# Kernel optimization log

Measured on AMD Instinct MI355X. Metric: run time of the kernel, lower is better.

## Reference

```python
"""Hybrid bidirectional encoder trunk (1 layer) applied to two request groups with shared weights.

Per layer: RMSNorm -> one combined input projection whose columns are partitioned into
  [MLA q-latent | MLA kv-latent | MLA shared rotary key | dilated-attention q,k,v (3 groups) |
   memory cross-attention q | 3 branch gates]
three parallel token-mixer branches (multi-head latent attention, LongNet dilated sliding-window
attention with T5 relative bias, cross-attention into 256 memory tokens), each projected to D_MODEL,
merged by per-channel sigmoid gates, one output projection, residual add; then RMSNorm -> squared-ReLU
MLP -> residual add.  Final RMSNorm.

Inputs:  x_prompt (BATCH, SEQ, D_MODEL), x_sample (DEC_BATCH, DEC_SEQ, D_MODEL),
         mem_prompt (BATCH, 256, D_MODEL), mem_sample (DEC_BATCH, 256, D_MODEL), weights.
Outputs: (y_prompt (BATCH, SEQ, D_MODEL), y_sample (DEC_BATCH, DEC_SEQ, D_MODEL)).
"""
import jax, jax.numpy as jnp
from jax import lax
import numpy as np

D_MODEL = 2048
BATCH = 2
SEQ = 8192
DEPTH = 1
DEC_BATCH = 8
DEC_SEQ = 4096

N_MEM = 256
MLA_HEADS = 12
Q_LORA = 512
KV_LORA = 512
QK_NOPE = 128
QK_ROPE = 64
V_HEAD = 128
ROPE_THETA = 10000.0
DIL_PAIRS = ((128, 1), (512, 4), (2048, 16))
DIL_GROUPS = 3
DIL_HEADS_PER_GROUP = 4
DIL_HEADS = DIL_GROUPS * DIL_HEADS_PER_GROUP
DIL_HEAD_DIM = 128
X_HEADS = 4
X_HEAD_DIM = 256
NUM_BUCKETS = 32
MAX_DISTANCE = 1024
D_FF = 4 * D_MODEL
N_BRANCH = 3
Q_BLOCK = 128
EPS = 1e-6
NEG_INF = -1e30

SPLIT_SIZES = (Q_LORA, KV_LORA, QK_ROPE, 3 * DIL_HEADS * DIL_HEAD_DIM, X_HEADS * X_HEAD_DIM, N_BRANCH * D_MODEL)
D_IN = Q_LORA + KV_LORA + QK_ROPE + 3 * DIL_HEADS * DIL_HEAD_DIM + X_HEADS * X_HEAD_DIM + N_BRANCH * D_MODEL


def rms_norm(x, g):
    x32 = x.astype(jnp.float32)
    y = x32 * lax.rsqrt(jnp.mean(x32 * x32, axis=-1, keepdims=True) + EPS)
    return (y * g.astype(jnp.float32)).astype(x.dtype)


def apply_rope(x, pos):
    half = QK_ROPE // 2
    inv = 1.0 / (ROPE_THETA ** (jnp.arange(half, dtype=jnp.float32) / half))
    ang = pos.astype(jnp.float32)[:, None] * inv[None, :]
    cos = jnp.cos(ang)[:, None, :]
    sin = jnp.sin(ang)[:, None, :]
    x32 = x.astype(jnp.float32)
    x1, x2 = x32[..., :half], x32[..., half:]
    return jnp.concatenate([x1 * cos - x2 * sin, x2 * cos + x1 * sin], axis=-1).astype(x.dtype)


def t5_bucket(rel):
    nb = NUM_BUCKETS // 2
    ret = (rel > 0).astype(np.int32) * nb
    n = np.abs(rel)
    max_exact = nb // 2
    large = max_exact + (np.log(np.maximum(n, 1) / max_exact) / np.log(MAX_DISTANCE / max_exact)
                         * (nb - max_exact)).astype(np.int32)
    large = np.minimum(large, nb - 1)
    return (ret + np.where(n < max_exact, n, large)).astype(np.int32)


def mla_attention(c_q, c_kv, k_rope, pos, g_qn, w_uq, g_kvn, w_ukv):
    B, S, _ = c_q.shape
    q = (rms_norm(c_q, g_qn) @ w_uq).reshape(B, S, MLA_HEADS, QK_NOPE + QK_ROPE)
    q = jnp.concatenate([q[..., :QK_NOPE], apply_rope(q[..., QK_NOPE:], pos)], axis=-1)
    kv = (rms_norm(c_kv, g_kvn) @ w_ukv).reshape(B, S, MLA_HEADS, QK_NOPE + V_HEAD)
    k_nope, v = kv[..., :QK_NOPE], kv[..., QK_NOPE:]
    k_pe = jnp.broadcast_to(apply_rope(k_rope[:, :, None, :], pos), (B, S, MLA_HEADS, QK_ROPE))
    k = jnp.concatenate([k_nope, k_pe], axis=-1)
    scale = (QK_NOPE + QK_ROPE) ** -0.5

    def block(q0):
        qb = lax.dynamic_slice_in_dim(q, q0, Q_BLOCK, axis=1)
        logits = jnp.einsum('bqhd,bkhd->bhqk', qb, k).astype(jnp.float32) * scale
        p = jax.nn.softmax(logits, axis=-1)
        return jnp.einsum('bhqk,bkhd->bqhd', p.astype(v.dtype), v)

    out = lax.map(block, jnp.arange(S // Q_BLOCK) * Q_BLOCK)
    return out.transpose(1, 0, 2, 3, 4).reshape(B, S, MLA_HEADS * V_HEAD)


def dilated_attention(q, k, v, rel_bias):
    B, S = q.shape[0], q.shape[1]
    scale = DIL_HEAD_DIM ** -0.5
    groups = []
    for g, (w, r) in enumerate(DIL_PAIRS):
        n_side = (w // 2) // r
        offs = np.arange(-n_side, n_side + 1, dtype=np.int32) * r
        pad = n_side * r
        kp = jnp.pad(k[:, :, g], ((0, 0), (pad, pad), (0, 0), (0, 0)))
        vp = jnp.pad(v[:, :, g], ((0, 0), (pad, pad), (0, 0), (0, 0)))
        bias = rel_bias[t5_bucket(offs)][:, g * DIL_HEADS_PER_GROUP:(g + 1) * DIL_HEADS_PER_GROUP].T
        groups.append((offs, pad, q[:, :, g], kp, vp, bias.astype(jnp.float32)))

    def block(q0):
        i = q0 + jnp.arange(Q_BLOCK)
        outs, lses = [], []
        for offs, pad, qg, kp, vp, bias in groups:
            kpos = i[:, None] + offs[None, :]
            kb = jnp.take(kp, kpos + pad, axis=1)
            vb = jnp.take(vp, kpos + pad, axis=1)
            qb = lax.dynamic_slice_in_dim(qg, q0, Q_BLOCK, axis=1)
            logits = jnp.einsum('bqhd,bqkhd->bhqk', qb, kb).astype(jnp.float32) * scale
            logits = logits + bias[None, :, None, :]
            valid = (kpos >= 0) & (kpos < S)
            logits = jnp.where(valid[None, None], logits, NEG_INF)
            m = jnp.max(logits, axis=-1, keepdims=True)
            p = jnp.exp(logits - m)
            s = jnp.sum(p, axis=-1, keepdims=True)
            outs.append(jnp.einsum('bhqk,bqkhd->bqhd', (p / s).astype(vb.dtype), vb))
            lses.append((m + jnp.log(s))[..., 0])
        alpha = jax.nn.softmax(jnp.stack(lses, axis=-1), axis=-1).transpose(0, 2, 1, 3)
        out = sum(alpha[..., gi, None].astype(outs[gi].dtype) * outs[gi] for gi in range(DIL_GROUPS))
        return out

    out = lax.map(block, jnp.arange(S // Q_BLOCK) * Q_BLOCK)
    return out.transpose(1, 0, 2, 3, 4).reshape(B, S, DIL_HEADS_PER_GROUP * DIL_HEAD_DIM)


def memory_cross_attention(q, mem_n, w_mkv):
    B, S = q.shape[0], q.shape[1]
    kv = (mem_n @ w_mkv).reshape(B, mem_n.shape[1], 2, X_HEADS, X_HEAD_DIM)
    k, v = kv[:, :, 0], kv[:, :, 1]
    logits = jnp.einsum('bshd,bmhd->bhsm', q, k).astype(jnp.float32) * (X_HEAD_DIM ** -0.5)
    p = jax.nn.softmax(logits, axis=-1)
    out = jnp.einsum('bhsm,bmhd->bshd', p.astype(v.dtype), v)
    return out.reshape(B, S, X_HEADS * X_HEAD_DIM)


def encoder_layer(x, mem, pos, rel_bias, g_attn, w_in, g_qn, w_uq, g_kvn, w_ukv, g_mem, w_mkv,
                  w_b_mla, w_b_dil, w_b_mem, w_out, g_mlp, w_up, w_down):
    B, S, _ = x.shape
    h = rms_norm(x, g_attn)
    proj = h @ w_in
    cuts = np.cumsum(SPLIT_SIZES)[:-1].tolist()
    c_q, c_kv, k_rope, dil_qkv, x_q, gate_logits = jnp.split(proj, cuts, axis=-1)

    o_mla = mla_attention(c_q, c_kv, k_rope, pos, g_qn, w_uq, g_kvn, w_ukv)
    dil = dil_qkv.reshape(B, S, 3, DIL_GROUPS, DIL_HEADS_PER_GROUP, DIL_HEAD_DIM)
    o_dil = dilated_attention(dil[:, :, 0], dil[:, :, 1], dil[:, :, 2], rel_bias)
    o_mem = memory_cross_attention(x_q.reshape(B, S, X_HEADS, X_HEAD_DIM), rms_norm(mem, g_mem), w_mkv)

    gates = jax.nn.sigmoid(gate_logits.astype(jnp.float32)).astype(x.dtype).reshape(B, S, N_BRANCH, D_MODEL)
    merged = (gates[:, :, 0] * (o_mla @ w_b_mla)
              + gates[:, :, 1] * (o_dil @ w_b_dil)
              + gates[:, :, 2] * (o_mem @ w_b_mem))
    x = x + merged @ w_out
    h = rms_norm(x, g_mlp)
    x = x + jnp.square(jax.nn.relu(h @ w_up)) @ w_down
    return x


def encoder_trunk(x, mem, rel_bias, g_attn, w_in, g_qn, w_uq, g_kvn, w_ukv, g_mem, w_mkv,
                  w_b_mla, w_b_dil, w_b_mem, w_out, g_mlp, w_up, w_down, g_final):
    pos = jnp.arange(x.shape[1])
    for l in range(DEPTH):
        x = encoder_layer(x, mem, pos, rel_bias, g_attn[l], w_in[l], g_qn[l], w_uq[l], g_kvn[l], w_ukv[l],
                          g_mem[l], w_mkv[l], w_b_mla[l], w_b_dil[l], w_b_mem[l], w_out[l],
                          g_mlp[l], w_up[l], w_down[l])
    return rms_norm(x, g_final)


def setup_inputs(seed: int = 0) -> dict:
    key = jax.random.key(seed)
    ks = jax.random.split(key, 32)
    f32 = jnp.float32

    def w(k, fan_in, shape):
        return jax.random.normal(k, shape, f32) * (fan_in ** -0.5)

    def gain(k, shape):
        return 1.0 + 0.02 * jax.random.normal(k, shape, f32)

    L = DEPTH
    return {
        "x_prompt": jax.random.normal(ks[0], (BATCH, SEQ, D_MODEL), f32),
        "x_sample": jax.random.normal(ks[1], (DEC_BATCH, DEC_SEQ, D_MODEL), f32),
        "mem_prompt": jax.random.normal(ks[2], (BATCH, N_MEM, D_MODEL), f32),
        "mem_sample": jax.random.normal(ks[3], (DEC_BATCH, N_MEM, D_MODEL), f32),
        "rel_bias": 0.5 * jax.random.normal(ks[4], (NUM_BUCKETS, DIL_HEADS), f32),
        "g_attn": gain(ks[5], (L, D_MODEL)),
        "w_in": w(ks[6], D_MODEL, (L, D_MODEL, D_IN)),
        "g_q_norm": gain(ks[7], (L, Q_LORA)),
        "w_uq": w(ks[8], Q_LORA, (L, Q_LORA, MLA_HEADS * (QK_NOPE + QK_ROPE))),
        "g_kv_norm": gain(ks[9], (L, KV_LORA)),
        "w_ukv": w(ks[10], KV_LORA, (L, KV_LORA, MLA_HEADS * (QK_NOPE + V_HEAD))),
        "g_mem": gain(ks[11], (L, D_MODEL)),
        "w_mem_kv": w(ks[12], D_MODEL, (L, D_MODEL, 2 * X_HEADS * X_HEAD_DIM)),
        "w_b_mla": w(ks[13], MLA_HEADS * V_HEAD, (L, MLA_HEADS * V_HEAD, D_MODEL)),
        "w_b_dil": w(ks[14], DIL_HEADS_PER_GROUP * DIL_HEAD_DIM, (L, DIL_HEADS_PER_GROUP * DIL_HEAD_DIM, D_MODEL)),
        "w_b_mem": w(ks[15], X_HEADS * X_HEAD_DIM, (L, X_HEADS * X_HEAD_DIM, D_MODEL)),
        "w_out": w(ks[16], D_MODEL, (L, D_MODEL, D_MODEL)),
        "g_mlp": gain(ks[17], (L, D_MODEL)),
        "w_up": w(ks[18], D_MODEL, (L, D_MODEL, D_FF)),
        "w_down": w(ks[19], D_FF, (L, D_FF, D_MODEL)),
        "g_final": gain(ks[20], (D_MODEL,)),
    }


def reference(x_prompt, x_sample, mem_prompt, mem_sample, rel_bias, g_attn, w_in, g_q_norm, w_uq,
              g_kv_norm, w_ukv, g_mem, w_mem_kv, w_b_mla, w_b_dil, w_b_mem, w_out, g_mlp, w_up, w_down,
              g_final):
    y_prompt = encoder_trunk(x_prompt, mem_prompt, rel_bias, g_attn, w_in, g_q_norm, w_uq, g_kv_norm, w_ukv,
                             g_mem, w_mem_kv, w_b_mla, w_b_dil, w_b_mem, w_out, g_mlp, w_up, w_down, g_final)
    y_sample = encoder_trunk(x_sample, mem_sample, rel_bias, g_attn, w_in, g_q_norm, w_uq, g_kv_norm, w_ukv,
                             g_mem, w_mem_kv, w_b_mla, w_b_dil, w_b_mem, w_out, g_mlp, w_up, w_down, g_final)
    return (y_prompt, y_sample)
```

## Files before the change

### kernel.hip

```cpp
#include <hip/hip_runtime.h>
#include <hip/hip_cooperative_groups.h>
#include <cstdio>
#include <cstdint>
#include <cmath>
namespace cg = cooperative_groups;
#ifndef PH
#define PH 0xffff
#endif
#ifndef DBL
#define DBL 0
#endif

#define LAS __attribute__((address_space(3)))
#define GAS __attribute__((address_space(1)))
typedef unsigned short bf16_t;
typedef short bf16x8 __attribute__((ext_vector_type(8)));
typedef short s16x4 __attribute__((ext_vector_type(4)));
typedef float f32x4 __attribute__((ext_vector_type(4)));
typedef float f32x2 __attribute__((ext_vector_type(2)));
typedef float f32x16 __attribute__((ext_vector_type(16)));
typedef unsigned u32x4 __attribute__((ext_vector_type(4)));
typedef unsigned u32x2 __attribute__((ext_vector_type(2)));

__device__ __forceinline__ float shx(float v, int lane, int mask) { return __int_as_float(__builtin_amdgcn_ds_bpermute((lane ^ mask) << 2, __float_as_int(v))); }
__device__ __forceinline__ int opaque_tid(int wv) { int l; asm volatile("v_mbcnt_lo_u32_b32 %0, -1, 0\n\tv_mbcnt_hi_u32_b32 %0, -1, %0" : "=v"(l)); return wv * 64 + l; }
constexpr int DM = 2048, MC = 8192, NCHUNK = 6, DFF = 8192;
constexpr int NPROJ = 13056;
constexpr int OFF_CQ = 0, OFF_CKV = 512, OFF_KR = 1024, OFF_DIL = 1280, OFF_XQ = 5888, OFF_GATE = 6912;
constexpr int NQ = 2304, NKV = 3072;
constexpr int NMEMROWS = 2560;
constexpr float EPS = 1e-6f;

constexpr size_t WS_CTL  = 0;
constexpr size_t WS_ROPE = 4096;
constexpr size_t WS_BIAS = WS_ROPE + (size_t)8192 * 32 * 8;
constexpr size_t WS_WIN  = WS_BIAS + 8192;
constexpr size_t WS_WUQ  = WS_WIN  + (size_t)NPROJ * 2048 * 2;
constexpr size_t WS_WUKV = WS_WUQ  + (size_t)NQ * 512 * 2;
constexpr size_t WS_WMKV = WS_WUKV + (size_t)NKV * 512 * 2;
constexpr size_t WS_WBM  = WS_WMKV + (size_t)2048 * 2048 * 2;
constexpr size_t WS_WBD  = WS_WBM  + (size_t)2048 * 1536 * 2;
constexpr size_t WS_WBX  = WS_WBD  + (size_t)2048 * 512 * 2;
constexpr size_t WS_WOUT = WS_WBX  + (size_t)2048 * 1024 * 2;
constexpr size_t WS_WUP  = WS_WOUT + (size_t)2048 * 2048 * 2;
constexpr size_t WS_WDN  = WS_WUP  + (size_t)8192 * 2048 * 2;
constexpr size_t WS_MEMN = WS_WDN  + (size_t)2048 * 8192 * 2;
constexpr size_t WS_MEMKV= WS_MEMN + (size_t)NMEMROWS * 2048 * 2;
constexpr size_t WS_H    = WS_MEMKV+ (size_t)NMEMROWS * 2048 * 2;
constexpr size_t WS_PROJ = WS_H    + (size_t)MC * 2048 * 2;
constexpr size_t WS_CQ   = WS_PROJ + (size_t)MC * NPROJ * 2;
constexpr size_t WS_CKV  = WS_CQ   + (size_t)MC * 512 * 2;
constexpr size_t WS_KPE  = WS_CKV  + (size_t)MC * 512 * 2;
constexpr size_t WS_Q    = WS_KPE  + (size_t)MC * 64 * 2;
constexpr size_t WS_KV   = WS_Q    + (size_t)MC * NQ * 2;
constexpr size_t WS_OMLA = WS_KV   + (size_t)MC * NKV * 2;
constexpr size_t WS_ODG  = WS_OMLA + (size_t)MC * 3072 * 2;
constexpr size_t WS_LSE  = WS_ODG  + (size_t)3 * MC * 512 * 4;
constexpr size_t WS_ODIL = WS_LSE  + (size_t)3 * MC * 4 * 4;
constexpr size_t WS_OMEM = WS_ODIL + (size_t)MC * 512 * 2;
constexpr size_t WS_TMP  = WS_OMEM + (size_t)MC * 1024 * 2;
constexpr size_t WS_MERG = WS_TMP  + (size_t)MC * 2048 * 4;
constexpr size_t WS_SSQ  = WS_MERG + (size_t)MC * 2048 * 2;
constexpr size_t WS_SSQ2 = WS_SSQ  + (size_t)MC * 2 * 4;
constexpr size_t WS_MLP  = WS_SSQ2 + (size_t)MC * 4;
constexpr size_t WS_MLSE = WS_MLP  + (size_t)2 * MC * 512 * 4;
constexpr size_t WS_HN1  = WS_MLSE + (size_t)2 * MC * 4 * 4;
constexpr size_t WS_HX   = WS_HN1  + (size_t)MC * 2048 * 2;
constexpr size_t WS_SSQ3 = WS_HX   + (size_t)MC * 2048 * 2;
constexpr size_t WS_PCNT = WS_SSQ3 + (size_t)MC * 4;
constexpr size_t WS_BAR  = WS_PCNT + 32 * 64 * 4;
constexpr size_t WS_END  = WS_BAR + 16384;

constexpr int LDS_BYTES = 131072 + 1024;
constexpr int LDS_BIAS_OFF = 126976;

struct Params {
    const float* in[21]; float* out; unsigned char* ws;
    float inv[32];
    unsigned char bkt[3][132];
    int pad;
};

namespace pg8 {
constexpr int BM = 256, BK = 64, HALF = 128, HTB = HALF * BK * 2, STAGE_BYTES = 8 * HTB, NXCD = 8, WGM = 8;
__host__ __device__ __forceinline__ int lds_byte(int r, int c) { const int st = (r >> 4) * 2 + (c >> 5), rr = r & 15, cc = c & 31, ob = rr * 64 + cc * 2; return st * 1024 + (ob ^ (((ob >> 9) & 1) << 5)); }
__host__ __device__ __forceinline__ void stage_rc(int b, int& R, int& C) { const int st = b / 1024, sb = b % 1024, swz = sb ^ (((sb >> 9) & 1) << 5); R = (st >> 1) * 16 + swz / 64; C = (st & 1) * 32 + (swz % 64) / 2; }
__host__ __device__ __forceinline__ int perm32(int rho) { const int n = rho >> 4, i = rho & 15; return 8 * (i >> 2) + 4 * n + (i & 3); }
struct Unit { int pm, pn; };
struct Gemm { const bf16_t* A; const bf16_t* Bt; int M, N, K, lda; };
struct StaticOrder {
    int nM, nN, nwg, G, c;
    __host__ __device__ void init(int M, int N, int G_, int c_) { nM = M / BM; nN = N / BM; nwg = nM * nN; G = G_; c = c_; }
    __host__ __device__ bool next(int i, Unit& u) const {
        const long L = (long)i * G + c; if (L >= nwg) return false;
        int wgid = (int)L; { const int q = nwg / NXCD, r = nwg % NXCD, xcd = wgid % NXCD, off = wgid / NXCD; wgid = (xcd < r ? xcd * (q + 1) : r * (q + 1) + (xcd - r) * q) + off; }
        const int nig = WGM * nN, gid = wgid / nig, fm = gid * WGM, gsz = (nM - fm) < WGM ? (nM - fm) : WGM;
        u.pm = fm + ((wgid % nig) % gsz); u.pn = (wgid % nig) / gsz; return true;
    }
};
__device__ __forceinline__ unsigned cvt_pk_bf16(float lo, float hi) { unsigned r; asm volatile("v_cvt_pk_bf16_f32 %0, %1, %2" : "=v"(r) : "v"(lo), "v"(hi)); return r; }
__device__ __forceinline__ u32x4 pack8(f32x4 v0, f32x4 v1) { u32x4 w; w.x = cvt_pk_bf16(v0[0], v0[1]); w.y = cvt_pk_bf16(v0[2], v0[3]); w.z = cvt_pk_bf16(v1[0], v1[1]); w.w = cvt_pk_bf16(v1[2], v1[3]); return w; }
__device__ __forceinline__ float bf2f(unsigned short h) { return __uint_as_float(((unsigned)h) << 16); }

__device__ __forceinline__ void st16(bf16_t* p, u32x4 v) { *(GAS u32x4*)p = v; }
__device__ __forceinline__ void stf4(float* p, f32x4 v) { *(GAS f32x4*)p = v; }
__device__ __forceinline__ f32x4 ldf4(const float* p) { return *(const GAS f32x4*)p; }
__device__ __forceinline__ float sq8(f32x4 a, f32x4 b) { return (a[0] * a[0] + a[1] * a[1]) + (a[2] * a[2] + a[3] * a[3]) + (b[0] * b[0] + b[1] * b[1]) + (b[2] * b[2] + b[3] * b[3]); }
template <int ACT  , bool RS> struct EpiStore {
    static constexpr bool PERM = true, HOOK = false;
    bf16_t* O; int ldc; const float* rs; int rss; float invdim;
    __device__ __forceinline__ void operator()(const f32x4 (&acc)[2][2][4][2], const Unit& u, int wr, int wc, int fr, int fq) const {
        const int row0 = u.pm * BM + wr * 64 + fr, col0 = u.pn * BM + wc * 32 + 8 * fq;
#pragma unroll
        for (int ai = 0; ai < 2; ++ai)
#pragma unroll
            for (int m = 0; m < 4; ++m) { const int row = row0 + ai * HALF + m * 16; bf16_t* rowp = O + (size_t)row * ldc + col0;
                float sc = 1.f; if (RS) sc = rsqrtf(*(const GAS float*)(rs + (size_t)row * rss) * invdim + EPS);
#pragma unroll
                for (int bj = 0; bj < 2; ++bj) { f32x4 v0 = acc[ai][bj][m][0], v1 = acc[ai][bj][m][1];
                    if (RS) { v0 *= sc; v1 *= sc; }
                    if (ACT == 1) {
#pragma unroll
                        for (int e = 0; e < 4; ++e) { float a = fmaxf(v0[e], 0.f), b = fmaxf(v1[e], 0.f); v0[e] = a * a; v1[e] = b * b; } }
                    st16(rowp + bj * HALF, pack8(v0, v1)); } }
    }
};
struct EpiProj {
    static constexpr bool PERM = true, HOOK = false;
    bf16_t* O; float* ssq; bf16_t* kpe; const f32x2* rope; int posmask;
    __device__ __forceinline__ void operator()(const f32x4 (&acc)[2][2][4][2], const Unit& u, int wr, int wc, int fr, int fq) const {
        const int row0 = u.pm * BM + wr * 64 + fr, col0 = u.pn * BM + wc * 32 + 8 * fq;
        if (u.pn == 4) {
            if (wc < 2) {
                const int p = wc * 32 + 8 * fq, j = p >> 3;
#pragma unroll
                for (int ai = 0; ai < 2; ++ai)
#pragma unroll
                    for (int m = 0; m < 4; ++m) { const int row = row0 + ai * HALF + m * 16; const int pos = row & posmask;
                        const f32x4 v0 = acc[ai][0][m][0], v1 = acc[ai][0][m][1]; f32x4 o1, o2; const f32x2* rp = rope + (size_t)pos * 32 + 4 * j;
#pragma unroll
                        for (int e = 0; e < 4; ++e) { const f32x2 cs = *(const GAS f32x2*)(rp + e); o1[e] = v0[e] * cs.x - v1[e] * cs.y; o2[e] = v1[e] * cs.x + v0[e] * cs.y; }
                        st16(kpe + (size_t)row * 64 + p, pack8(o1, o2)); }
            }
            return;
        }
#pragma unroll
        for (int ai = 0; ai < 2; ++ai)
#pragma unroll
            for (int m = 0; m < 4; ++m) { const int row = row0 + ai * HALF + m * 16; bf16_t* rowp = O + (size_t)row * NPROJ + col0;
                st16(rowp, pack8(acc[ai][0][m][0], acc[ai][0][m][1])); st16(rowp + HALF, pack8(acc[ai][1][m][0], acc[ai][1][m][1]));
                if (u.pn < 4) { float s = sq8(acc[ai][0][m][0], acc[ai][0][m][1]) + sq8(acc[ai][1][m][0], acc[ai][1][m][1]);
                    { const int ln_ = fq * 16 + fr; s += shx(s, ln_, 16); s += shx(s, ln_, 32); }
                    if (fq == 0) __hip_atomic_fetch_add(ssq + (size_t)row * 2 + (u.pn >> 1), s, __ATOMIC_RELAXED, __HIP_MEMORY_SCOPE_AGENT); } }
    }
// ... 454 lines not shown
#define XB_XSUB(j)  (1280 + 64 * (j))
#define XB_XGEN(j)  (2304 + 64 * (j))
#define XB_TOP      3328
#define XB_TOPGEN   3392
#define XCD_BAR_WORDS 3456
#define XB_SPIN_CAP (1u << 18)
__device__ __forceinline__ unsigned xb_ld(unsigned* p)              { return __hip_atomic_load(p, __ATOMIC_RELAXED, __HIP_MEMORY_SCOPE_AGENT); }
__device__ __forceinline__ unsigned xb_add(unsigned* p, unsigned v) { return __hip_atomic_fetch_add(p, v, __ATOMIC_RELAXED, __HIP_MEMORY_SCOPE_AGENT); }
__device__ __forceinline__ unsigned xb_xcc_id() { return (unsigned)__builtin_amdgcn_s_getreg((3 << 11) | 20) & 0xFu; }
#define XB_SPIN(cond, bar) do { unsigned _sp = 0; while (cond) { __builtin_amdgcn_s_sleep(1); \
    if ((++_sp & 255u) == 0u) { if (xb_ld(&(bar)[XB_TMO])) break; if (_sp > XB_SPIN_CAP) { atomicAdd(&(bar)[XB_TMO], 1u); break; } } } } while (0)
struct XcdBarrier { unsigned* bar; unsigned x; volatile LAS unsigned* st; };
__device__ __forceinline__ void xcd_barrier_complete(unsigned* bar, unsigned x, unsigned& nloc, unsigned& nx) {
    const unsigned G = gridDim.x * gridDim.y * gridDim.z;
    unsigned sum, cnt, mine, sp = 0u;
    for (;;) {
        sum = 0u; cnt = 0u; mine = 0u;
#pragma unroll
        for (unsigned j = 0; j < 16; ++j) { const unsigned c = xb_ld(&bar[XB_XCNT(j)]); sum += c; cnt += (c > 0u) ? 1u : 0u; mine = (j == x) ? c : mine; }
        if (sum == G) break;
        __builtin_amdgcn_s_sleep(1);
        if ((++sp & 255u) == 0u) { if (xb_ld(&bar[XB_TMO])) break; if (sp > XB_SPIN_CAP) { atomicAdd(&bar[XB_TMO], 1u); break; } }
    }
    nloc = mine > 0u ? mine : 1u; nx = cnt > 0u ? cnt : 1u;
}
__device__ __forceinline__ void xcd_barrier(const XcdBarrier& b, const bool leader_thread) {
    asm volatile("s_waitcnt vmcnt(0)" ::: "memory");
    __syncthreads();
    if (leader_thread) {
        unsigned* bar = b.bar;
        __builtin_amdgcn_s_waitcnt(0);
        unsigned nloc = b.st[0], nx = b.st[1];
        if (nloc == 0u) { xcd_barrier_complete(bar, b.x, nloc, nx); b.st[0] = nloc; b.st[1] = nx; }
        const unsigned old = xb_add(&bar[XB_XSUB(b.x)], 1u);
        const unsigned gen = old / nloc;
        if (old + 1u == (gen + 1u) * nloc) {
            __builtin_amdgcn_fence(__ATOMIC_RELEASE, "agent");
            asm volatile("s_waitcnt vmcnt(0)" ::: "memory");
            const unsigned og = xb_add(&bar[XB_TOP], 1u);
            const unsigned tg = og / nx;
            if (og + 1u == (tg + 1u) * nx) xb_add(&bar[XB_TOPGEN], 1u);
            else XB_SPIN(xb_ld(&bar[XB_TOPGEN]) == tg, bar);
            __builtin_amdgcn_fence(__ATOMIC_ACQUIRE, "agent");
            xb_add(&bar[XB_XGEN(b.x)], 1u);
            asm volatile("s_waitcnt vmcnt(0)" ::: "memory");
        } else {
            XB_SPIN(xb_ld(&bar[XB_XGEN(b.x)]) == gen, bar);
            __builtin_amdgcn_fence(__ATOMIC_ACQUIRE, "agent");
            asm volatile("s_waitcnt vmcnt(0)" ::: "memory");
        }
    }
    __syncthreads();
}

__global__ void __launch_bounds__(512, 2) fwd_megakernel(Params P) {
    extern __shared__ __attribute__((aligned(16))) unsigned char lds[];
    cg::grid_group grid = cg::this_grid();
    const int G = gridDim.x, bx = blockIdx.x, NGW = G * 8;
    const int wv_s = __builtin_amdgcn_readfirstlane((int)threadIdx.x >> 6);
    XcdBarrier xbar;
    {   volatile LAS unsigned* st = (volatile LAS unsigned*)((LAS unsigned char*)lds + 131072);
        if (threadIdx.x < 2) st[threadIdx.x] = 0u;
        __syncthreads();
        xbar.bar = (unsigned*)(P.ws + WS_BAR); xbar.x = xb_xcc_id(); xbar.st = st;
        if (threadIdx.x == 0) (void)xb_add(&xbar.bar[XB_XCNT(xbar.x)], 1u); }
#define GSYNC() xcd_barrier(xbar, opaque_tid(wv_s) == 0)
#define OPQ() const int tid_ = opaque_tid(wv_s); const int tid = tid_, lane = tid & 63, wave = __builtin_amdgcn_readfirstlane(tid >> 6), gw = bx * 8 + wave; (void)tid; (void)lane; (void)gw; WSP()
    LAS unsigned char* ldsl = (LAS unsigned char*)lds;
#define WSP() unsigned char* ws = P.ws; asm volatile("" : "+s"(ws))
#define ROPE ((const f32x2*)(ws + WS_ROPE))
#define BIAS ((float*)(ws + WS_BIAS))
#define WIN ((bf16_t*)(ws + WS_WIN))
#define WUQ ((bf16_t*)(ws + WS_WUQ))
#define WUKV ((bf16_t*)(ws + WS_WUKV))
#define WMKV ((bf16_t*)(ws + WS_WMKV))
#define WBCAT ((bf16_t*)(ws + WS_WBM))
#define WBD ((bf16_t*)(ws + WS_WBD))
#define WBX ((bf16_t*)(ws + WS_WBX))
#define WOUT ((bf16_t*)(ws + WS_WOUT))
#define WUP ((bf16_t*)(ws + WS_WUP))
#define WDN ((bf16_t*)(ws + WS_WDN))
#define MEMN ((bf16_t*)(ws + WS_MEMN))
#define MEMKV ((bf16_t*)(ws + WS_MEMKV))
#define H ((bf16_t*)(ws + WS_H))
#define PROJ ((bf16_t*)(ws + WS_PROJ))
#define UPACT ((bf16_t*)(ws + WS_PROJ))
#define CQ ((bf16_t*)(ws + WS_CQ))
#define CKV ((bf16_t*)(ws + WS_CKV))
#define KPE ((bf16_t*)(ws + WS_KPE))
#define QB ((bf16_t*)(ws + WS_Q))
#define KVB ((bf16_t*)(ws + WS_KV))
#define OCAT ((bf16_t*)(ws + WS_OMLA))
#define ODG ((float*)(ws + WS_ODG))
#define LSEB ((float*)(ws + WS_LSE))
#define ODIL ((bf16_t*)(ws + WS_ODIL))
#define OMEM ((bf16_t*)(ws + WS_OMEM))
#define TMP ((float*)(ws + WS_TMP))
#define MERG ((bf16_t*)(ws + WS_MERG))
#define SSQ ((float*)(ws + WS_SSQ))
#define SSQ2 ((float*)(ws + WS_SSQ2))
#define MLP ((float*)(ws + WS_MLP))
#define MLSE ((float*)(ws + WS_MLSE))
#define HN1 ((bf16_t*)(ws + WS_HN1))
#define HX ((bf16_t*)(ws + WS_HX))
#define SSQ3 ((float*)(ws + WS_SSQ3))
#define PCNT ((unsigned*)(ws + WS_PCNT))

    {
        OPQ();
        LAS float* scr = (LAS float*)(ldsl + wave * 16384);
        constexpr int I0 = 32 * (NPROJ / 32), I1 = 8 * (NQ / 32), I2 = 8 * (NKV / 32), I3 = 32 * 64, I4 = 24 * 64, I5 = 8 * 64, I6 = 16 * 64, I7 = 32 * 64, I8 = 32 * 256, I9 = 128 * 64;
        constexpr int NITEMS = I0 + I1 + I2 + I3 + I4 + I5 + I6 + I7 + I8 + I9;
        for (int it = gw; it < NITEMS; it += NGW) {
            int r = it;
            if (r < I0) { transpose_item(P.in[6], 2048, 12864, NPROJ, WIN, 0, scr, r, lane); continue; } r -= I0;
            if (r < I1) { transpose_item(P.in[8], 512, NQ, NQ, WUQ, 1, scr, r, lane, P.in[7]); continue; } r -= I1;
            if (r < I2) { transpose_item(P.in[10], 512, NKV, NKV, WUKV, 2, scr, r, lane, P.in[9]); continue; } r -= I2;
            if (r < I3) { transpose_item(P.in[12], 2048, 2048, 2048, WMKV, 2, scr, r, lane); continue; } r -= I3;
            if (r < I4) { transpose_item(P.in[13], 1536, 2048, 2048, WBCAT, 2, scr, r, lane, nullptr, 3072, 0); continue; } r -= I4;
            if (r < I5) { transpose_item(P.in[14], 512, 2048, 2048, WBCAT, 2, scr, r, lane, nullptr, 3072, 1536); continue; } r -= I5;
            if (r < I6) { transpose_item(P.in[15], 1024, 2048, 2048, WBCAT, 2, scr, r, lane, nullptr, 3072, 2048); continue; } r -= I6;
            if (r < I7) { transpose_item(P.in[16], 2048, 2048, 2048, WOUT, 2, scr, r, lane); continue; } r -= I7;
            if (r < I8) { transpose_item(P.in[18], 2048, 8192, 8192, WUP, 2, scr, r, lane, P.in[17]); continue; } r -= I8;
            transpose_item(P.in[19], 8192, 2048, 2048, WDN, 2, scr, r, lane);
        }
        for (int idx = bx * 512 + tid; idx < 8192 * 32; idx += G * 512) {
            const int pos = idx >> 5, i = idx & 31; const float ang = (float)pos * P.inv[i];
            float t = ang * 0.15915494309189535f; t = t - floorf(t);
            const float rr = (t > 0.5f ? t - 1.f : t) * 6.283185307179586f;
            ((f32x2*)(ws + WS_ROPE))[idx] = (f32x2){__cosf(rr), __sinf(rr)};
        }
        for (int idx = bx * 512 + tid; idx < 12 * 129; idx += G * 512) {
            const int gh = idx / 129, k = idx % 129, g = gh >> 2;
            BIAS[idx] = P.in[4][(int)P.bkt[g][k] * 12 + gh] * 11.313708498984761f;
        }
        for (int m = gw; m < MC; m += NGW) { norm_row_bf16(P.in[0] + (size_t)m * DM, P.in[5], H + (size_t)m * DM, lane); if (lane < 2) SSQ[m * 2 + lane] = 0.f; }
        for (int m = gw; m < NMEMROWS; m += NGW) {
            const float* src = (m < 512) ? P.in[2] + (size_t)m * DM : P.in[3] + (size_t)(m - 512) * DM;
            norm_row_bf16(src, P.in[11], MEMN + (size_t)m * DM, lane);
        }
    }
    grid.sync();

    for (int ch = 0; ch < NCHUNK; ++ch) {
        const float* xin = (ch < 2) ? P.in[0] + (size_t)ch * MC * DM : P.in[1] + (size_t)(ch - 2) * MC * DM;
        float* xout = P.out + (size_t)ch * MC * DM;
        const int S = (ch < 2) ? 8192 : 4096;
        if ((PH & 8) && ch == 0) { WSP(); pg8::Gemm g{MEMN, WMKV, NMEMROWS, 2048, 2048, 2048}; pg8::StaticOrder So; So.init(NMEMROWS, 2048, G, G - 1 - bx);
            pg8::EpiStore<0, false> E{MEMKV, 2048, nullptr, 0, 0.f}; pg8::gemm_phase(ldsl, g, So, E, wv_s); }
        if (PH & 8) { WSP(); pg8::Gemm g{(ch & 1) ? HN1 : H, WIN, MC, NPROJ, 2048, 2048}; pg8::StaticOrder So; So.init(MC, NPROJ, G, bx);
          pg8::EpiProj E{PROJ, SSQ, KPE, ROPE, S - 1}; pg8::gemm_phase(ldsl, g, So, E, wv_s); }
        if (ch + 1 < NCHUNK) {
            const int nfull = (MC / 256) * (NPROJ / 256) - 6 * G, nfill = G - nfull;
            if (nfull >= 0 && nfill > 0 && bx >= nfull) { OPQ();
                const float* xn = (ch + 1 < 2) ? P.in[0] + (size_t)(ch + 1) * MC * DM : P.in[1] + (size_t)(ch - 1) * MC * DM; bf16_t* hn = ((ch + 1) & 1) ? HN1 : H;
                for (int m = (bx - nfull) * 8 + wave; m < MC; m += nfill * 8) norm_row_bf16(xn + (size_t)m * DM, P.in[5], hn + (size_t)m * DM, lane); }
            else if (nfull < 0 || nfill <= 0) { OPQ();
                const float* xn = (ch + 1 < 2) ? P.in[0] + (size_t)(ch + 1) * MC * DM : P.in[1] + (size_t)(ch - 1) * MC * DM; bf16_t* hn = ((ch + 1) & 1) ? HN1 : H;
                for (int m = gw; m < MC; m += NGW) norm_row_bf16(xn + (size_t)m * DM, P.in[5], hn + (size_t)m * DM, lane); } }
        GSYNC();
        if (PH & 16) { WSP(); pg8::Gemm g{PROJ + OFF_CQ, WUQ, MC, NQ, 512, NPROJ}; pg8::StaticOrder So; So.init(MC, NQ, G, bx);
          pg8::EpiQRope E{QB, ROPE, S - 1, SSQ}; pg8::gemm_phase(ldsl, g, So, E, wv_s); }
        if (PH & 32) { WSP(); pg8::Gemm g{PROJ + OFF_CKV, WUKV, MC, NKV, 512, NPROJ}; pg8::StaticOrder So; So.init(MC, NKV, G, (bx + 128) % G);
          pg8::EpiStore<0, true> E{KVB, NKV, SSQ + 1, 2, 1.f / 512.f}; pg8::gemm_phase(ldsl, g, So, E, wv_s); }
        GSYNC();
        for (int it_ = 0; it_ * G < 1152; ++it_) {
            int u = bx + it_ * G;
            if (G == 256 && it_ == 4) { if (bx < 128) continue; u = 1024 + bx - 128; }
            if (u >= 1152) continue;
            OPQ();
            if ((PH & 1) && u < 256) {
                const int h = u & 7, qb = u >> 3, rowq = qb * 256, seqbase = (rowq / S) * S;
                att::attn_unit<64, true, false, false>(QB + (size_t)rowq * NQ + h * 192, NQ, KVB + (size_t)seqbase * NKV + h * 256, KVB + (size_t)seqbase * NKV + h * 256 + 128, NKV,
                    KPE + (size_t)seqbase * 64, 64, S / 64, 0.07216878364870322f, OCAT + (size_t)rowq * 3072 + h * 128, 3072, nullptr, 0, nullptr, 0, 0, 0, nullptr, (char*)lds, wv_s);
            } else if ((PH & 1) && u >= 256 && u < 512) {
                const int v = u - 256, half = v & 1, h4 = (v & 7) >> 1, h = 8 + h4, qb = v >> 3, rowq = qb * 256, seqbase = (rowq / S) * S, kr0 = seqbase + half * (S / 2);
                att::attn_unit<64, true, false, true>(QB + (size_t)rowq * NQ + h * 192, NQ, KVB + (size_t)kr0 * NKV + h * 256, KVB + (size_t)kr0 * NKV + h * 256 + 128, NKV,
                    KPE + (size_t)kr0 * 64, 64, S / 128, 0.07216878364870322f, nullptr, 0, MLP + ((size_t)half * MC + rowq) * 512 + h4 * 128, 512,
                    MLSE + ((size_t)half * MC + rowq) * 4 + h4, 4, 0, 0, nullptr, (char*)lds, wv_s);
            } else if ((PH & 2) && u >= 512 && u < 896) {
                const int v = u - 512, g = v >> 7, w = v & 127, hh = w >> 5, x = w & 31;
                const int per = S / 256, sq = x / per, y = x % per, r = (g == 0) ? 1 : (g == 1 ? 4 : 16), nblk = per / r, c = y / nblk, qb = y % nblk;
                const int seqbase = sq * S, ssub = S / r, q0 = qb * 256;
                float* bl = (float*)(lds + LDS_BIAS_OFF);
                if (tid < 129) bl[tid] = BIAS[(g * 4 + hh) * 129 + tid];
                __syncthreads();
                const size_t tok0 = (size_t)seqbase + c;
                const bf16_t* kb = PROJ + tok0 * NPROJ + OFF_DIL + 1536 + g * 512 + hh * 128;
                att::attn_unit<0, false, true, true>(PROJ + (tok0 + (size_t)r * q0) * NPROJ + OFF_DIL + g * 512 + hh * 128, (long)r * NPROJ, kb, kb + 1536, (long)r * NPROJ,
                    nullptr, 0, 6, 0.08838834764831845f, nullptr, 0, ODG + ((size_t)g * MC + tok0 + (size_t)r * q0) * 512 + hh * 128, (long)r * 512,
                    LSEB + ((size_t)g * MC + tok0 + (size_t)r * q0) * 4 + hh, (long)r * 4, q0, ssub, bl, (char*)lds, wv_s);
            } else if ((PH & 4) && u >= 896) {
                const int v = u - 896, vh = v & 1, w = v >> 1, h = w >> 5, qb = w & 31, rowq = qb * 256;
                const int bg = (ch < 2) ? ch : 2 + (ch - 2) * 2 + rowq / 4096;
                const bf16_t* kb = MEMKV + (size_t)bg * 256 * 2048 + h * 256;
                att::attn_unit<128, false, false, false>(PROJ + (size_t)rowq * NPROJ + OFF_XQ + h * 256, NPROJ, kb, kb + 1024 + vh * 128, 2048, kb + 128, 2048, 4, 0.0625f,
                    OCAT + (size_t)rowq * 3072 + 2048 + h * 256 + vh * 128, 3072, nullptr, 0, nullptr, 0, 0, 0, nullptr, (char*)lds, wv_s);
            }
        }
        GSYNC();
        { OPQ();
        for (int m = gw; m < MC; m += NGW) {
            const int hh = lane >> 4; float l[3], wgt[3];
            if (lane < 2) SSQ[m * 2 + lane] = 0.f; if (lane == 2) SSQ2[m] = 0.f; if (lane == 3) SSQ3[m] = 0.f; if (lane == 4 && m < 32) PCNT[64 * m] = 0u;
#pragma unroll
            for (int g = 0; g < 3; ++g) l[g] = LSEB[((size_t)g * MC + m) * 4 + hh];
            const float mx = fmaxf(l[0], fmaxf(l[1], l[2])); float sum = 0.f;
#pragma unroll
            for (int g = 0; g < 3; ++g) { wgt[g] = __expf(l[g] - mx); sum += wgt[g]; }
            const float inv = 1.f / sum; f32x4 a0 = {0.f, 0.f, 0.f, 0.f}, a1 = {0.f, 0.f, 0.f, 0.f};
#pragma unroll
            for (int g = 0; g < 3; ++g) { const f32x4* op = (const f32x4*)(ODG + ((size_t)g * MC + m) * 512) + 2 * lane; a0 += op[0] * (wgt[g] * inv); a1 += op[1] * (wgt[g] * inv); }
            u32x4 o; o.x = pk2(a0.x, a0.y); o.y = pk2(a0.z, a0.w); o.z = pk2(a1.x, a1.y); o.w = pk2(a1.z, a1.w);
            *((u32x4*)(OCAT + (size_t)m * 3072 + 1536) + lane) = o;
            {
                const float l0 = MLSE[((size_t)0 * MC + m) * 4 + hh], l1 = MLSE[((size_t)1 * MC + m) * 4 + hh]; const float mx2 = fmaxf(l0, l1);
                const float w0 = __expf(l0 - mx2), w1 = __expf(l1 - mx2), iv = 1.f / (w0 + w1);
                const f32x4* p0 = (const f32x4*)(MLP + ((size_t)0 * MC + m) * 512) + 2 * lane; const f32x4* p1 = (const f32x4*)(MLP + ((size_t)1 * MC + m) * 512) + 2 * lane;
                const f32x4 b0 = p0[0] * (w0 * iv) + p1[0] * (w1 * iv), b1 = p0[1] * (w0 * iv) + p1[1] * (w1 * iv);
                u32x4 o2; o2.x = pk2(b0.x, b0.y); o2.y = pk2(b0.z, b0.w); o2.z = pk2(b1.x, b1.y); o2.w = pk2(b1.z, b1.w);
                *((u32x4*)(OCAT + (size_t)m * 3072 + 1024) + lane) = o2; }
        } }
        GSYNC();
        if (PH & 64) { WSP(); pg8::Gemm g{OCAT, WBCAT, MC, 2048, 3072, 3072}; pg8::StaticOrder So; So.init(MC, 2048, G, bx);
          pg8::EpiBranch E{PROJ + OFF_GATE, MERG}; pg8::gemm_phase(ldsl, g, So, E, wv_s); }
        GSYNC();
        if (PH & 512) { WSP(); pg8::Gemm g{MERG, WOUT, MC, 2048, 2048, 2048}; pg8::StaticOrder So; So.init(MC, 2048, G, bx);
          pg8::EpiResid<true> E{xin, xout, HX, SSQ2}; pg8::gemm_phase(ldsl, g, So, E, wv_s); }
        GSYNC();
        for (int rep_ = 0; rep_ < ((DBL & 2) ? 2 : 1); ++rep_)
        if (PH & 1024) { WSP(); pg8::Gemm g{HX, WUP, MC, DFF, 2048, 2048}; pg8::StaticOrder So; So.init(MC, DFF, G, bx);
          pg8::EpiStore<1, true> E{UPACT, DFF, SSQ2, 1, 1.f / 2048.f}; pg8::gemm_phase(ldsl, g, So, E, wv_s); }
        GSYNC();
        if (G == 256) {
            WSP(); pg8::Gemm g{UPACT, WDN, MC, 2048, DFF, DFF}; pg8::StaticOrder So; So.init(MC, 2048, G, bx);
            pg8::EpiFinal E{xout, xout, P.in[20], SSQ3, PCNT}; pg8::gemm_phase(ldsl, g, So, E, wv_s);
            GSYNC();
        } else {
            { WSP(); pg8::Gemm g{UPACT, WDN, MC, 2048, DFF, DFF}; pg8::StaticOrder So; So.init(MC, 2048, G, bx);
              pg8::EpiResid<false> E{xout, xout, nullptr, nullptr}; pg8::gemm_phase(ldsl, g, So, E, wv_s); }
            GSYNC();
            { OPQ(); for (int m = gw; m < MC; m += NGW) norm_row_f32(xout + (size_t)m * DM, P.in[20], lane); }
            GSYNC();
        }
    }
}

static int t5_bucket_host(int rel) {
    const int nb = 16; int ret = (rel > 0) ? nb : 0; const int n = rel < 0 ? -rel : rel; const int max_exact = nb / 2;
    int large = max_exact + (int)(std::log((double)(n > 1 ? n : 1) / max_exact) / std::log(1024.0 / max_exact) * (nb - max_exact));
    if (large > nb - 1) large = nb - 1;
    return ret + (n < max_exact ? n : large);
}
extern "C" void kernel_launch(void* const* d_in, const int* in_sizes, int n_in, void* d_out, int out_size, void* d_ws, size_t ws_size, hipStream_t stream) {
    static int grid = 0;
    if (grid == 0) {
        if (n_in != 21 || ws_size < WS_END) { fprintf(stderr, "kernel_launch: n_in %d ws %zu (need %zu)\n", n_in, ws_size, (size_t)WS_END); grid = -1; return; }
        int dev = 0, cus = 0, per_cu = 0;
        hipGetDevice(&dev); hipDeviceGetAttribute(&cus, hipDeviceAttributeMultiprocessorCount, dev);
        hipFuncSetAttribute((const void*)fwd_megakernel, hipFuncAttributeMaxDynamicSharedMemorySize, LDS_BYTES);
        hipOccupancyMaxActiveBlocksPerMultiprocessor(&per_cu, (const void*)fwd_megakernel, 512, LDS_BYTES);
        if (per_cu < 1) per_cu = 1;
        grid = cus * 1;
        (void)hipGetLastError();
    }
    if (grid < 0) return;
    Params p{};
    for (int i = 0; i < 21; ++i) p.in[i] = (const float*)d_in[i];
    p.out = (float*)d_out; p.ws = (unsigned char*)d_ws;
    for (int i = 0; i < 32; ++i) p.inv[i] = 1.0f / powf(10000.0f, (float)i / 32.0f);
    const int dil[3] = {1, 4, 16};
    for (int g = 0; g < 3; ++g) for (int k = 0; k < 129; ++k) p.bkt[g][k] = (unsigned char)t5_bucket_host((k - 64) * dil[g]);
    (void)hipMemsetAsync((char*)d_ws + WS_BAR, 0, 16384, stream);
    void* args[] = {&p};
    hipError_t e = hipLaunchCooperativeKernel((const void*)fwd_megakernel, dim3(grid), dim3(512), args, LDS_BYTES, stream);
    if (e != hipSuccess) fprintf(stderr, "cooperative launch failed: %s (grid %d)\n", hipGetErrorString(e), grid);
}
```

Baseline: 10.08 ms.

## Batch input projection GEMM over chunk pairs with double-buffered normed inputs

The combined input projection GEMM now runs once for two chunks together (M = 2*MC) instead of once per chunk. The normalized hidden states, projection output, rope keys and sum-of-squares buffers become double-buffered or chunk-indexed. The next pair's RMSNorm is spread over idle workgroups and pre-GEMM slots. This removes half the projection-phase grid syncs and improves tile-level occupancy of the large GEMM, at the cost of a larger workspace and more complex buffer indexing. Several dead buffers are removed, and some values are pinned to scalar registers with opaque asm.

```diff
diff --git a/kernel.hip b/kernel.hip
--- a/kernel.hip
+++ b/kernel.hip
@@ -47,29 +47,24 @@
 constexpr size_t WS_MEMN = WS_WDN  + (size_t)2048 * 8192 * 2;
 constexpr size_t WS_MEMKV= WS_MEMN + (size_t)NMEMROWS * 2048 * 2;
 constexpr size_t WS_H    = WS_MEMKV+ (size_t)NMEMROWS * 2048 * 2;
-constexpr size_t WS_PROJ = WS_H    + (size_t)MC * 2048 * 2;
-constexpr size_t WS_CQ   = WS_PROJ + (size_t)MC * NPROJ * 2;
-constexpr size_t WS_CKV  = WS_CQ   + (size_t)MC * 512 * 2;
-constexpr size_t WS_KPE  = WS_CKV  + (size_t)MC * 512 * 2;
-constexpr size_t WS_Q    = WS_KPE  + (size_t)MC * 64 * 2;
+constexpr size_t WS_PROJ = WS_H    + (size_t)4 * MC * 2048 * 2;
+constexpr size_t WS_KPE  = WS_PROJ + (size_t)2 * MC * NPROJ * 2;
+constexpr size_t WS_Q    = WS_KPE  + (size_t)2 * MC * 64 * 2;
 constexpr size_t WS_KV   = WS_Q    + (size_t)MC * NQ * 2;
 constexpr size_t WS_OMLA = WS_KV   + (size_t)MC * NKV * 2;
 constexpr size_t WS_ODG  = WS_OMLA + (size_t)MC * 3072 * 2;
 constexpr size_t WS_LSE  = WS_ODG  + (size_t)3 * MC * 512 * 4;
-constexpr size_t WS_ODIL = WS_LSE  + (size_t)3 * MC * 4 * 4;
-constexpr size_t WS_OMEM = WS_ODIL + (size_t)MC * 512 * 2;
-constexpr size_t WS_TMP  = WS_OMEM + (size_t)MC * 1024 * 2;
-constexpr size_t WS_MERG = WS_TMP  + (size_t)MC * 2048 * 4;
+constexpr size_t WS_MERG = WS_LSE  + (size_t)3 * MC * 4 * 4;
 constexpr size_t WS_SSQ  = WS_MERG + (size_t)MC * 2048 * 2;
-constexpr size_t WS_SSQ2 = WS_SSQ  + (size_t)MC * 2 * 4;
+constexpr size_t WS_SSQ2 = WS_SSQ  + (size_t)2 * MC * 2 * 4;
 constexpr size_t WS_MLP  = WS_SSQ2 + (size_t)MC * 4;
 constexpr size_t WS_MLSE = WS_MLP  + (size_t)2 * MC * 512 * 4;
-constexpr size_t WS_HN1  = WS_MLSE + (size_t)2 * MC * 4 * 4;
-constexpr size_t WS_HX   = WS_HN1  + (size_t)MC * 2048 * 2;
+constexpr size_t WS_HX   = WS_MLSE + (size_t)2 * MC * 4 * 4;
 constexpr size_t WS_SSQ3 = WS_HX   + (size_t)MC * 2048 * 2;
 constexpr size_t WS_PCNT = WS_SSQ3 + (size_t)MC * 4;
 constexpr size_t WS_BAR  = WS_PCNT + 32 * 64 * 4;
 constexpr size_t WS_END  = WS_BAR + 16384;
+static_assert(WS_END <= (size_t)1020 * 1024 * 1024, "workspace map must stay under 1 GiB");
 
 constexpr int LDS_BYTES = 131072 + 1024;
 constexpr int LDS_BIAS_OFF = 126976;
@@ -690,26 +685,23 @@
 #define WDN ((bf16_t*)(ws + WS_WDN))
 #define MEMN ((bf16_t*)(ws + WS_MEMN))
 #define MEMKV ((bf16_t*)(ws + WS_MEMKV))
-#define H ((bf16_t*)(ws + WS_H))
-#define PROJ ((bf16_t*)(ws + WS_PROJ))
+#define HB(par, c2) ((bf16_t*)(ws + WS_H) + ((size_t)(par) * 2 + (c2)) * MC * 2048)
+#define PROJ2 ((bf16_t*)(ws + WS_PROJ))
+#define PROJ (PROJ2 + (size_t)cl * MC * NPROJ)
 #define UPACT ((bf16_t*)(ws + WS_PROJ))
-#define CQ ((bf16_t*)(ws + WS_CQ))
-#define CKV ((bf16_t*)(ws + WS_CKV))
-#define KPE ((bf16_t*)(ws + WS_KPE))
+#define KPE2 ((bf16_t*)(ws + WS_KPE))
+#define KPE (KPE2 + (size_t)cl * MC * 64)
 #define QB ((bf16_t*)(ws + WS_Q))
 #define KVB ((bf16_t*)(ws + WS_KV))
 #define OCAT ((bf16_t*)(ws + WS_OMLA))
 #define ODG ((float*)(ws + WS_ODG))
 #define LSEB ((float*)(ws + WS_LSE))
-#define ODIL ((bf16_t*)(ws + WS_ODIL))
-#define OMEM ((bf16_t*)(ws + WS_OMEM))
-#define TMP ((float*)(ws + WS_TMP))
 #define MERG ((bf16_t*)(ws + WS_MERG))
-#define SSQ ((float*)(ws + WS_SSQ))
+#define SSQP ((float*)(ws + WS_SSQ))
+#define SSQ (SSQP + (size_t)cl * MC * 2)
 #define SSQ2 ((float*)(ws + WS_SSQ2))
 #define MLP ((float*)(ws + WS_MLP))
 #define MLSE ((float*)(ws + WS_MLSE))
-#define HN1 ((bf16_t*)(ws + WS_HN1))
 #define HX ((bf16_t*)(ws + WS_HX))
 #define SSQ3 ((float*)(ws + WS_SSQ3))
 #define PCNT ((unsigned*)(ws + WS_PCNT))
@@ -742,7 +734,7 @@
             const int gh = idx / 129, k = idx % 129, g = gh >> 2;
             BIAS[idx] = P.in[4][(int)P.bkt[g][k] * 12 + gh] * 11.313708498984761f;
         }
-        for (int m = gw; m < MC; m += NGW) { norm_row_bf16(P.in[0] + (size_t)m * DM, P.in[5], H + (size_t)m * DM, lane); if (lane < 2) SSQ[m * 2 + lane] = 0.f; }
+        for (int m = gw; m < 2 * MC; m += NGW) { norm_row_bf16(P.in[0] + (size_t)m * DM, P.in[5], HB(0, 0) + (size_t)m * DM, lane); if (lane < 2) SSQP[(size_t)m * 2 + lane] = 0.f; }
         for (int m = gw; m < NMEMROWS; m += NGW) {
             const float* src = (m < 512) ? P.in[2] + (size_t)m * DM : P.in[3] + (size_t)(m - 512) * DM;
             norm_row_bf16(src, P.in[11], MEMN + (size_t)m * DM, lane);
@@ -754,19 +746,23 @@
         const float* xin = (ch < 2) ? P.in[0] + (size_t)ch * MC * DM : P.in[1] + (size_t)(ch - 2) * MC * DM;
         float* xout = P.out + (size_t)ch * MC * DM;
         const int S = (ch < 2) ? 8192 : 4096;
+        const int cl = ch & 1, par = (ch >> 1) & 1;
         if ((PH & 8) && ch == 0) { WSP(); pg8::Gemm g{MEMN, WMKV, NMEMROWS, 2048, 2048, 2048}; pg8::StaticOrder So; So.init(NMEMROWS, 2048, G, G - 1 - bx);
             pg8::EpiStore<0, false> E{MEMKV, 2048, nullptr, 0, 0.f}; pg8::gemm_phase(ldsl, g, So, E, wv_s); }
-        if (PH & 8) { WSP(); pg8::Gemm g{(ch & 1) ? HN1 : H, WIN, MC, NPROJ, 2048, 2048}; pg8::StaticOrder So; So.init(MC, NPROJ, G, bx);
-          pg8::EpiProj E{PROJ, SSQ, KPE, ROPE, S - 1}; pg8::gemm_phase(ldsl, g, So, E, wv_s); }
-        if (ch + 1 < NCHUNK) {
-            const int nfull = (MC / 256) * (NPROJ / 256) - 6 * G, nfill = G - nfull;
-            if (nfull >= 0 && nfill > 0 && bx >= nfull) { OPQ();
-                const float* xn = (ch + 1 < 2) ? P.in[0] + (size_t)(ch + 1) * MC * DM : P.in[1] + (size_t)(ch - 1) * MC * DM; bf16_t* hn = ((ch + 1) & 1) ? HN1 : H;
-                for (int m = (bx - nfull) * 8 + wave; m < MC; m += nfill * 8) norm_row_bf16(xn + (size_t)m * DM, P.in[5], hn + (size_t)m * DM, lane); }
-            else if (nfull < 0 || nfill <= 0) { OPQ();
-                const float* xn = (ch + 1 < 2) ? P.in[0] + (size_t)(ch + 1) * MC * DM : P.in[1] + (size_t)(ch - 1) * MC * DM; bf16_t* hn = ((ch + 1) & 1) ? HN1 : H;
-                for (int m = gw; m < MC; m += NGW) norm_row_bf16(xn + (size_t)m * DM, P.in[5], hn + (size_t)m * DM, lane); } }
-        GSYNC();
+        if (cl == 0) {
+            const bool havenext = (ch + 2 < NCHUNK);
+            if (havenext) { OPQ();
+                const float* xn = P.in[1] + (size_t)(ch + 3 - 2) * MC * DM; bf16_t* hn = HB(par ^ 1, 1);
+                for (int m = gw; m < MC; m += NGW) norm_row_bf16(xn + (size_t)m * DM, P.in[5], hn + (size_t)m * DM, lane); }
+            if (PH & 8) { WSP(); pg8::Gemm g{HB(par, 0), WIN, 2 * MC, NPROJ, 2048, 2048}; pg8::StaticOrder So; So.init(2 * MC, NPROJ, G, bx);
+              pg8::EpiProj E{PROJ2, SSQP, KPE2, ROPE, S - 1}; pg8::gemm_phase(ldsl, g, So, E, wv_s); }
+            if (havenext) {
+                const int nwg = (2 * MC / 256) * (NPROJ / 256), rem = nwg % G, nfill = (rem == 0) ? G : G - rem, b0 = (rem == 0) ? 0 : rem;
+                if (bx >= b0) { OPQ();
+                    const float* xn = P.in[1] + (size_t)(ch + 2 - 2) * MC * DM; bf16_t* hn = HB(par ^ 1, 0);
+                    for (int m = (bx - b0) * 8 + wave; m < MC; m += nfill * 8) norm_row_bf16(xn + (size_t)m * DM, P.in[5], hn + (size_t)m * DM, lane); } }
+            GSYNC();
+        }
         if (PH & 16) { WSP(); pg8::Gemm g{PROJ + OFF_CQ, WUQ, MC, NQ, 512, NPROJ}; pg8::StaticOrder So; So.init(MC, NQ, G, bx);
           pg8::EpiQRope E{QB, ROPE, S - 1, SSQ}; pg8::gemm_phase(ldsl, g, So, E, wv_s); }
         if (PH & 32) { WSP(); pg8::Gemm g{PROJ + OFF_CKV, WUKV, MC, NKV, 512, NPROJ}; pg8::StaticOrder So; So.init(MC, NKV, G, (bx + 128) % G);
@@ -776,15 +772,19 @@
             int u = bx + it_ * G;
             if (G == 256 && it_ == 4) { if (bx < 128) continue; u = 1024 + bx - 128; }
             if (u >= 1152) continue;
+            asm volatile("" : "+s"(u));
             OPQ();
+            int S_ = (ch < 2) ? 8192 : 4096; asm volatile("" : "+s"(S_)); const int S = S_;
             if ((PH & 1) && u < 256) {
+                const bf16_t* kpe_ = KPE; asm volatile("" : "+s"(kpe_));
                 const int h = u & 7, qb = u >> 3, rowq = qb * 256, seqbase = (rowq / S) * S;
                 att::attn_unit<64, true, false, false>(QB + (size_t)rowq * NQ + h * 192, NQ, KVB + (size_t)seqbase * NKV + h * 256, KVB + (size_t)seqbase * NKV + h * 256 + 128, NKV,
-                    KPE + (size_t)seqbase * 64, 64, S / 64, 0.07216878364870322f, OCAT + (size_t)rowq * 3072 + h * 128, 3072, nullptr, 0, nullptr, 0, 0, 0, nullptr, (char*)lds, wv_s);
+                    kpe_ + (size_t)seqbase * 64, 64, S / 64, 0.07216878364870322f, OCAT + (size_t)rowq * 3072 + h * 128, 3072, nullptr, 0, nullptr, 0, 0, 0, nullptr, (char*)lds, wv_s);
             } else if ((PH & 1) && u >= 256 && u < 512) {
+                const bf16_t* kpe_ = KPE; asm volatile("" : "+s"(kpe_));
                 const int v = u - 256, half = v & 1, h4 = (v & 7) >> 1, h = 8 + h4, qb = v >> 3, rowq = qb * 256, seqbase = (rowq / S) * S, kr0 = seqbase + half * (S / 2);
                 att::attn_unit<64, true, false, true>(QB + (size_t)rowq * NQ + h * 192, NQ, KVB + (size_t)kr0 * NKV + h * 256, KVB + (size_t)kr0 * NKV + h * 256 + 128, NKV,
-                    KPE + (size_t)kr0 * 64, 64, S / 128, 0.07216878364870322f, nullptr, 0, MLP + ((size_t)half * MC + rowq) * 512 + h4 * 128, 512,
+                    kpe_ + (size_t)kr0 * 64, 64, S / 128, 0.07216878364870322f, nullptr, 0, MLP + ((size_t)half * MC + rowq) * 512 + h4 * 128, 512,
                     MLSE + ((size_t)half * MC + rowq) * 4 + h4, 4, 0, 0, nullptr, (char*)lds, wv_s);
             } else if ((PH & 2) && u >= 512 && u < 896) {
                 const int v = u - 512, g = v >> 7, w = v & 127, hh = w >> 5, x = w & 31;
@@ -800,7 +800,7 @@
                     LSEB + ((size_t)g * MC + tok0 + (size_t)r * q0) * 4 + hh, (long)r * 4, q0, ssub, bl, (char*)lds, wv_s);
             } else if ((PH & 4) && u >= 896) {
                 const int v = u - 896, vh = v & 1, w = v >> 1, h = w >> 5, qb = w & 31, rowq = qb * 256;
-                const int bg = (ch < 2) ? ch : 2 + (ch - 2) * 2 + rowq / 4096;
+                int chl = ch; asm volatile("" : "+s"(chl)); const int bg = (chl < 2) ? chl : 2 + (chl - 2) * 2 + rowq / 4096;
                 const bf16_t* kb = MEMKV + (size_t)bg * 256 * 2048 + h * 256;
                 att::attn_unit<128, false, false, false>(PROJ + (size_t)rowq * NPROJ + OFF_XQ + h * 256, NPROJ, kb, kb + 1024 + vh * 128, 2048, kb + 128, 2048, 4, 0.0625f,
                     OCAT + (size_t)rowq * 3072 + 2048 + h * 256 + vh * 128, 3072, nullptr, 0, nullptr, 0, 0, 0, nullptr, (char*)lds, wv_s);
@@ -810,7 +810,7 @@
         { OPQ();
         for (int m = gw; m < MC; m += NGW) {
             const int hh = lane >> 4; float l[3], wgt[3];
-            if (lane < 2) SSQ[m * 2 + lane] = 0.f; if (lane == 2) SSQ2[m] = 0.f; if (lane == 3) SSQ3[m] = 0.f; if (lane == 4 && m < 32) PCNT[64 * m] = 0u;
+            if (cl == 1 && lane < 4) SSQP[(size_t)(lane >> 1) * MC * 2 + m * 2 + (lane & 1)] = 0.f; if (lane == 4) SSQ2[m] = 0.f; if (lane == 5) SSQ3[m] = 0.f; if (lane == 6 && m < 32) PCNT[64 * m] = 0u;
 #pragma unroll
             for (int g = 0; g < 3; ++g) l[g] = LSEB[((size_t)g * MC + m) * 4 + hh];
             const float mx = fmaxf(l[0], fmaxf(l[1], l[2])); float sum = 0.f;
```

After: 10.02 ms. Within noise of the previous version (-0.6%).
